# Optimization experiments

Measured on AMD Instinct MI355X. Metric: run time of the kernel, lower is better.

Reference implementation:

```python
"""One inference step of a 4-layer hybrid causal decoder trunk, run for a prompt group and a sample group that share every parameter array.

Layer l (sandwich RMSNorm around every sub-layer; post-norm output added to the residual):
  x += 0.5 * post(SwiGLU_a(pre(x)))                          (macaron half-step FFN #1)
  even l: x += post(W_out[ B*conv3(C*h) | pool_mix(u) ])     (A short gated conv || B multi-scale pooling)
          with [h | C | B | u] = W_in pre(x)  (one combined input projection)
  odd  l: x += post(W_o SWA_GQA_sinks(pre(x)))               (C: sliding-window GQA, T5 relative bias, sinks)
  x += 0.5 * post(SwiGLU_b(pre(x)))                          (macaron half-step FFN #2)

Inputs:
  x_prompt   (BATCH, SEQ, D_MODEL)          positions 0..SEQ-1
  x_sample   (DEC_BATCH, DEC_SEQ, D_MODEL)  positions PAST_LEN..PAST_LEN+DEC_SEQ-1
  state_conv (N_EVEN, DEC_BATCH, CONV_K-1, D_CONV)       last 2 conv-input rows (C*h) per even layer
  state_pool (N_EVEN, DEC_BATCH, POOL_CTX, D_POOL)       last 15 pooling-input rows (u) per even layer
  cache_k    (N_ODD, DEC_BATCH, KV_BUF, N_KV_HEADS, HEAD_DIM)  last KV_BUF keys per odd layer
  cache_v    (N_ODD, DEC_BATCH, KV_BUF, N_KV_HEADS, HEAD_DIM)  last KV_BUF values per odd layer
  followed by the weights.

Returns (y_prompt, y_sample,
         conv_prompt (N_EVEN, BATCH, 2, D_CONV), pool_prompt (N_EVEN, BATCH, 15, D_POOL),
         k_prompt (N_ODD, BATCH, KV_BUF, N_KV_HEADS, HEAD_DIM), v_prompt (same),
         conv_sample (N_EVEN, DEC_BATCH, 2, D_CONV), pool_sample (N_EVEN, DEC_BATCH, 15, D_POOL),
         k_sample (N_ODD, DEC_BATCH, KV_BUF, N_KV_HEADS, HEAD_DIM), v_sample (same))
with y_prompt (BATCH, SEQ, D_MODEL) and y_sample (DEC_BATCH, DEC_SEQ, D_MODEL).
"""
import math
import jax, jax.numpy as jnp
from jax import lax

D_MODEL = 2048
BATCH = 4
SEQ = 2048
DEPTH = 4
DEC_BATCH = 32
DEC_SEQ = 8
PAST_LEN = 16384

N_EVEN = (DEPTH + 1) // 2
N_ODD = DEPTH // 2
D_FF = ((8 * D_MODEL // 3 + 127) // 128) * 128
D_CONV = D_MODEL // 2
CONV_K = 3
D_POOL = D_MODEL // 2
POOL_WINDOWS = (2, 4, 8, 16)
N_POOL_GROUPS = len(POOL_WINDOWS)
POOL_GW = D_POOL // N_POOL_GROUPS
POOL_CTX = max(POOL_WINDOWS) - 1
HEAD_DIM = 64
N_HEADS = D_MODEL // HEAD_DIM
N_KV_HEADS = N_HEADS // 8
GQ = N_HEADS // N_KV_HEADS
WINDOW = 128
BLOCK = WINDOW
KV_BUF = min(WINDOW, PAST_LEN)
ATTN_SCALE = HEAD_DIM ** -0.5
N_BUCKETS = 32
MAX_DISTANCE = 128
EPS = 1e-6
NEG = -1e30


def rms_norm(x, g):
    xf = x.astype(jnp.float32)
    y = xf * lax.rsqrt(jnp.mean(xf * xf, axis=-1, keepdims=True) + EPS)
    return (y * g.astype(jnp.float32)).astype(x.dtype)


def swiglu(x, w_in, w_out):
    gate, up = jnp.split(x @ w_in, 2, axis=-1)
    return (jax.nn.silu(gate) * up) @ w_out


def short_conv(v, ctx, w):
    L = v.shape[1]
    ext = jnp.concatenate([ctx.astype(v.dtype), v], axis=1)
    y = w[0] * ext[:, 0:L]
    for k in range(1, CONV_K):
        y = y + w[k] * ext[:, k:k + L]
    return y, ext[:, -(CONV_K - 1):]


def pool_mix(u, ctx, p0, w_grp, scale):
    N, L, _ = u.shape
    ext = jnp.concatenate([ctx.astype(u.dtype), u], axis=1)
    extf = ext.astype(jnp.float32)
    cs = jnp.concatenate([jnp.zeros((N, 1, D_POOL), jnp.float32), jnp.cumsum(extf, axis=1)], axis=1)
    end = cs[:, POOL_CTX + 1:POOL_CTX + 1 + L]
    pos = p0 + jnp.arange(L)
    uf = u.astype(jnp.float32)
    outs = []
    for gi, w in enumerate(POOL_WINDOWS):
        c0, c1 = gi * POOL_GW, (gi + 1) * POOL_GW
        start = cs[:, POOL_CTX + 1 - w:POOL_CTX + 1 - w + L, c0:c1]
        cnt = jnp.minimum(w, pos + 1).astype(jnp.float32)[None, :, None]
        outs.append((end[..., c0:c1] - start) / cnt - uf[..., c0:c1])
    d = jnp.stack(outs, axis=2).astype(u.dtype)
    y = jnp.einsum('nlgc,gcd->nlgd', d, w_grp).reshape(N, L, D_POOL)
    return y * scale, ext[:, -POOL_CTX:]


def t5_bucket(dist):
    max_exact = N_BUCKETS // 2
    n = jnp.maximum(dist, 0)
    ratio = jnp.log(jnp.maximum(n, 1).astype(jnp.float32) / max_exact) / math.log(MAX_DISTANCE / max_exact)
    large = jnp.minimum(max_exact + (ratio * (N_BUCKETS - max_exact)).astype(jnp.int32), N_BUCKETS - 1)
    return jnp.where(n < max_exact, n, large)


def sink_attend(q, k, v, dist, valid, sinks, rel_bias):
    Qn, Sn = dist.shape
    s = jnp.einsum('nbqkgd,nbskd->nbkgqs', q, k, preferred_element_type=jnp.float32) * ATTN_SCALE
    bias = rel_bias[t5_bucket(dist)].astype(jnp.float32)
    s = s + bias.transpose(2, 0, 1).reshape(N_KV_HEADS, GQ, Qn, Sn)
    s = jnp.where(valid[None, :, None, None], s, NEG)
    sink = sinks.astype(jnp.float32).reshape(N_KV_HEADS, GQ)[:, :, None, None]
    m = jnp.maximum(jnp.max(s, axis=-1, keepdims=True), sink)
    p = jnp.exp(s - m)
    p = p / (jnp.sum(p, axis=-1, keepdims=True) + jnp.exp(sink - m))
    return jnp.einsum('nbkgqs,nbskd->nbqkgd', p.astype(v.dtype), v)


def attn_prompt(q, k, v, sinks, rel_bias):
    N, L = q.shape[:2]
    nb = L // BLOCK
    qb = q.reshape(N, nb, BLOCK, N_KV_HEADS, GQ, HEAD_DIM)

    def band(t):
        tb = t.reshape(N, nb, BLOCK, N_KV_HEADS, HEAD_DIM)
        prev = jnp.concatenate([jnp.zeros_like(tb[:, :1]), tb[:, :-1]], axis=1)
        return jnp.concatenate([prev, tb], axis=2)

    qi = jnp.arange(BLOCK)[:, None]
    sj = jnp.arange(2 * BLOCK)[None, :]
    dist = BLOCK + qi - sj
    blk = jnp.arange(nb)[:, None, None]
    valid = (dist >= 0) & (dist <= WINDOW) & ((blk - 1) * BLOCK + sj >= 0)
    o = sink_attend(qb, band(k), band(v), dist, valid, sinks, rel_bias)
    return o.reshape(N, L, N_HEADS * HEAD_DIM)


def attn_sample(q, k, v, k_ctx, v_ctx, sinks, rel_bias):
    N, L = q.shape[:2]
    W = k_ctx.shape[1]
    kk = jnp.concatenate([k_ctx.astype(k.dtype), k], axis=1)
    vv = jnp.concatenate([v_ctx.astype(v.dtype), v], axis=1)
    qi = jnp.arange(L)[:, None]
    sj = jnp.arange(W + L)[None, :]
    dist = qi + W - sj
    valid = ((dist >= 0) & (dist <= WINDOW))[None]
    o = sink_attend(q.reshape(N, 1, L, N_KV_HEADS, GQ, HEAD_DIM), kk[:, None], vv[:, None],
                    dist, valid, sinks, rel_bias)
    return o.reshape(N, L, N_HEADS * HEAD_DIM), kk[:, -W:], vv[:, -W:]


def _trunk(x, conv_ctx, pool_ctx, k_ctx, v_ctx, p0, prompt, norm_g, w_ffn_in, w_ffn_out,
           w_mix_in, conv_w, pool_w, pool_scale, w_mix_out, w_qkv, w_o, attn_sinks, rel_bias):
    new_conv, new_pool, new_k, new_v = [], [], [], []
    for i in range(DEPTH):
        g = norm_g[i]
        x = x + 0.5 * rms_norm(swiglu(rms_norm(x, g[0]), w_ffn_in[i, 0], w_ffn_out[i, 0]), g[1])
        h = rms_norm(x, g[2])
        j = i // 2
        if i % 2 == 0:
            z = h @ w_mix_in[j]
            hc, gc, gb, u = jnp.split(z, [D_CONV, 2 * D_CONV, 3 * D_CONV], axis=-1)
            yc, cc = short_conv(gc * hc, conv_ctx[j], conv_w[j])
            yp, pc = pool_mix(u, pool_ctx[j], p0, pool_w[j], pool_scale[j])
            mix = jnp.concatenate([gb * yc, yp], axis=-1) @ w_mix_out[j]
            new_conv.append(cc)
            new_pool.append(pc)
        else:
            n, l = h.shape[:2]
            q, k, v = jnp.split(h @ w_qkv[j], [N_HEADS * HEAD_DIM, (N_HEADS + N_KV_HEADS) * HEAD_DIM], axis=-1)
            k = k.reshape(n, l, N_KV_HEADS, HEAD_DIM)
            v = v.reshape(n, l, N_KV_HEADS, HEAD_DIM)
            if prompt:
                att = attn_prompt(q, k, v, attn_sinks[j], rel_bias)
                kc, vc = k[:, -KV_BUF:], v[:, -KV_BUF:]
            else:
                att, kc, vc = attn_sample(q, k, v, k_ctx[j], v_ctx[j], attn_sinks[j], rel_bias)
            mix = att @ w_o[j]
            new_k.append(kc)
            new_v.append(vc)
        x = x + rms_norm(mix, g[3])
        x = x + 0.5 * rms_norm(swiglu(rms_norm(x, g[4]), w_ffn_in[i, 1], w_ffn_out[i, 1]), g[5])
    return x, jnp.stack(new_conv), jnp.stack(new_pool), jnp.stack(new_k), jnp.stack(new_v)


def setup_inputs(seed: int = 0) -> dict:
    key = jax.random.key(seed)
    ks = jax.random.split(key, 18)

    def nrm(k, shape, scale):
        return jax.random.normal(k, shape, jnp.float32) * scale

    return {
        "x_prompt": nrm(ks[0], (BATCH, SEQ, D_MODEL), 1.0),
        "x_sample": nrm(ks[1], (DEC_BATCH, DEC_SEQ, D_MODEL), 1.0),
        "state_conv": nrm(ks[2], (N_EVEN, DEC_BATCH, CONV_K - 1, D_CONV), 1.0),
        "state_pool": nrm(ks[3], (N_EVEN, DEC_BATCH, POOL_CTX, D_POOL), 1.0),
        "cache_k": nrm(ks[4], (N_ODD, DEC_BATCH, KV_BUF, N_KV_HEADS, HEAD_DIM), 1.0),
        "cache_v": nrm(ks[5], (N_ODD, DEC_BATCH, KV_BUF, N_KV_HEADS, HEAD_DIM), 1.0),
        "norm_g": 1.0 + nrm(ks[6], (DEPTH, 6, D_MODEL), 0.05),
        "w_ffn_in": nrm(ks[7], (DEPTH, 2, D_MODEL, 2 * D_FF), D_MODEL ** -0.5),
        "w_ffn_out": nrm(ks[8], (DEPTH, 2, D_FF, D_MODEL), D_FF ** -0.5),
        "w_mix_in": nrm(ks[9], (N_EVEN, D_MODEL, 3 * D_CONV + D_POOL), D_MODEL ** -0.5),
        "conv_w": nrm(ks[10], (N_EVEN, CONV_K, D_CONV), CONV_K ** -0.5),
        "pool_w": nrm(ks[11], (N_EVEN, N_POOL_GROUPS, POOL_GW, POOL_GW), POOL_GW ** -0.5),
        "pool_scale": 1.0 + nrm(ks[12], (N_EVEN, D_POOL), 0.1),
        "w_mix_out": nrm(ks[13], (N_EVEN, D_CONV + D_POOL, D_MODEL), (D_CONV + D_POOL) ** -0.5),
        "w_qkv": nrm(ks[14], (N_ODD, D_MODEL, (N_HEADS + 2 * N_KV_HEADS) * HEAD_DIM), D_MODEL ** -0.5),
        "w_o": nrm(ks[15], (N_ODD, N_HEADS * HEAD_DIM, D_MODEL), (N_HEADS * HEAD_DIM) ** -0.5),
        "attn_sinks": nrm(ks[16], (N_ODD, N_HEADS), 0.5),
        "rel_bias": nrm(ks[17], (N_BUCKETS, N_HEADS), 0.5),
    }


def reference(x_prompt, x_sample, state_conv, state_pool, cache_k, cache_v, norm_g, w_ffn_in,
              w_ffn_out, w_mix_in, conv_w, pool_w, pool_scale, w_mix_out, w_qkv, w_o,
              attn_sinks, rel_bias):
    nbp = x_prompt.shape[0]
    conv0 = jnp.zeros((N_EVEN, nbp, CONV_K - 1, D_CONV), x_prompt.dtype)
    pool0 = jnp.zeros((N_EVEN, nbp, POOL_CTX, D_POOL), x_prompt.dtype)
    y_prompt, conv_p, pool_p, k_p, v_p = _trunk(
        x_prompt, conv0, pool0, None, None, 0, True, norm_g, w_ffn_in, w_ffn_out,
        w_mix_in, conv_w, pool_w, pool_scale, w_mix_out, w_qkv, w_o, attn_sinks, rel_bias)
    y_sample, conv_s, pool_s, k_s, v_s = _trunk(
        x_sample, state_conv, state_pool, cache_k, cache_v, PAST_LEN, False, norm_g, w_ffn_in,
        w_ffn_out, w_mix_in, conv_w, pool_w, pool_scale, w_mix_out, w_qkv, w_o, attn_sinks, rel_bias)
    return (y_prompt, y_sample, conv_p, pool_p, k_p, v_p, conv_s, pool_s, k_s, v_s)
```

## Files before the change

### kernel.hip

```cpp
#include <hip/hip_runtime.h>
#include <cstdio>
#include <cstdint>

#define LAS __attribute__((address_space(3)))
#define GAS __attribute__((address_space(1)))

namespace pg8 {
typedef unsigned short bf16_t;
typedef short bf16x8 __attribute__((ext_vector_type(8)));
typedef float f32x4 __attribute__((ext_vector_type(4)));
typedef float f32x2 __attribute__((ext_vector_type(2)));
typedef unsigned u32x4 __attribute__((ext_vector_type(4)));
constexpr int BM = 256, BK = 64, HALF = 128, HTB = HALF * BK * 2, STAGE_BYTES = 8 * HTB, NXCD = 8, WGM = 8;

__host__ __device__ __forceinline__ int lds_byte(int r, int c) { const int st = (r >> 4) * 2 + (c >> 5), rr = r & 15, cc = c & 31, ob = rr * 64 + cc * 2; return st * 1024 + (ob ^ (((ob >> 9) & 1) << 5)); }
__host__ __device__ __forceinline__ void stage_rc(int b, int& R, int& C) { const int st = b / 1024, sb = b % 1024, swz = sb ^ (((sb >> 9) & 1) << 5); R = (st >> 1) * 16 + swz / 64; C = (st & 1) * 32 + (swz % 64) / 2; }
__host__ __device__ __forceinline__ int perm32(int rho) { const int n = rho >> 4, i = rho & 15; return 8 * (i >> 2) + 4 * n + (i & 3); }

struct Unit { int pm, pn; };
struct Gemm { const bf16_t* A; const bf16_t* Bt; int M, N, K, lda, ldb, a_grp; };

struct StaticOrder {
    int nM, nN, nwg, G, c;
    __host__ __device__ void init(int M, int N, int G_, int c_) { nM = M / BM; nN = N / BM; nwg = nM * nN; G = G_; c = c_; }
    __host__ __device__ bool next(int i, Unit& u) const {
        const long L = (long)i * G + c; if (L >= nwg) return false;
        int wgid = (int)L; { const int q = nwg / NXCD, r = nwg % NXCD, xcd = wgid % NXCD, off = wgid / NXCD; wgid = (xcd < r ? xcd * (q + 1) : r * (q + 1) + (xcd - r) * q) + off; }
        const int nig = WGM * nN, gid = wgid / nig, fm = gid * WGM, gsz = (nM - fm) < WGM ? (nM - fm) : WGM;
        u.pm = fm + ((wgid % nig) % gsz); u.pn = (wgid % nig) / gsz; return true;
    }
    __device__ __forceinline__ void a_ready(const Unit&) const {}
    __device__ __forceinline__ void done(const Unit&) const {}
};

__device__ __forceinline__ unsigned cvt_pk_bf16(float lo, float hi) { unsigned r; asm volatile("v_cvt_pk_bf16_f32 %0, %1, %2" : "=v"(r) : "v"(lo), "v"(hi)); return r; }
// ... 49 lines not shown
                *(u32x4*)rowp = w; }
    }
};

template <class Epi, class Sched, bool ALIGN_EPI = false, bool SP2 = false>
__device__ __forceinline__ void gemm_phase(LAS unsigned char* lds, const Gemm g, const Sched& S, const Epi& E) {
    int tid = threadIdx.x; asm volatile("" : "+v"(tid));
    const int wid = __builtin_amdgcn_readfirstlane(tid >> 6), lane = tid & 63, wr = wid >> 2, wc = wid & 3, fr = lane & 15, fq = lane >> 4;
    const int K = g.K, nt = K / BK;
    unsigned voffA[2], voffB[2];
#pragma unroll
    for (int i = 0; i < 2; ++i) { int R, C; stage_rc(tid * 16 + i * 8192, R, C); const int Rb = Epi::PERM ? ((R & ~31) + perm32(R & 31)) : R;
        voffA[i] = (unsigned)(R * g.lda + C) * 2u; voffB[i] = (unsigned)(Rb * g.ldb + C) * 2u; }
    const size_t kstep = (size_t)(BK * 2);
    const size_t hstepA = (size_t)HALF * g.lda * 2, hstepB = (size_t)HALF * g.ldb * 2;
    const size_t tstepA = 2 * hstepA, tstepB = 2 * hstepB;
    const unsigned ldsw = (unsigned)wid * 1024u;
    const int aoff = lds_byte(wr * 64 + fr, fq * 8), boff = lds_byte(wc * 32 + fr, fq * 8);
#define PG8_SA(b, h) (((b) * 2 + (h)) * HTB)
#define PG8_SB(b, h) ((4 + (b) * 2 + (h)) * HTB)
#define PG8_STAGE(bufoff, gbase, voff) do { _Pragma("unroll") for (int _i = 0; _i < 2; ++_i) \
        __builtin_amdgcn_global_load_lds((const unsigned*)((const char*)(gbase) + (voff)[_i]), (LAS unsigned*)(lds + (bufoff) + ldsw + _i * 8192), 16, 0, 0); } while (0)
#define PG8_LDA(dst, b, h) do { _Pragma("unroll") for (int m = 0; m < 4; ++m) _Pragma("unroll") for (int k = 0; k < 2; ++k) dst[m][k] = *(const LAS bf16x8*)(lds + PG8_SA(b, h) + aoff + m * 2048 + k * 1024); } while (0)
#define PG8_LDB(dst, b, h) do { _Pragma("unroll") for (int n = 0; n < 2; ++n) _Pragma("unroll") for (int k = 0; k < 2; ++k) dst[n][k] = *(const LAS bf16x8*)(lds + PG8_SB(b, h) + boff + n * 2048 + k * 1024); } while (0)
#define PG8_MMA(ai, bj, At, Bt) do { __builtin_amdgcn_s_setprio(1); _Pragma("unroll") for (int m = 0; m < 4; ++m) _Pragma("unroll") for (int n = 0; n < 2; ++n) _Pragma("unroll") for (int k = 0; k < 2; ++k) \
        acc[ai][bj][m][n] = __builtin_amdgcn_mfma_f32_16x16x32_bf16(Bt[n][k], At[m][k], acc[ai][bj][m][n], 0, 0, 0); __builtin_amdgcn_s_setprio(0); } while (0)
#define PG8_WAIT_V(n) asm volatile("s_waitcnt vmcnt(" #n ")" ::: "memory")
#define PG8_WAIT_L(n) asm volatile("s_waitcnt lgkmcnt(" #n ")" ::: "memory")
#define PG8_BAR __builtin_amdgcn_s_barrier()
#define PG8_SCHED __builtin_amdgcn_sched_barrier(0)
    Unit cur, nxt; int ui = 0;
    if (!S.next(0, cur)) return;
    f32x4 acc[2][2][4][2];
#pragma unroll
    for (int a = 0; a < 2; ++a)
#pragma unroll
        for (int b = 0; b < 2; ++b)
#pragma unroll
            for (int m = 0; m < 4; ++m)
#pragma unroll
                for (int n = 0; n < 2; ++n) acc[a][b][m][n] = (f32x4){0.f, 0.f, 0.f, 0.f};
    bf16x8 At[4][2], B0[2][2], B1[2][2];
    const char* cA = (const char*)g.A + (size_t)cur.pm * tstepA + (size_t)cur.pn * g.a_grp * 2; const char* cB = (const char*)g.Bt + (size_t)cur.pn * tstepB;
    S.a_ready(cur);
    if constexpr (SP2) {
        PG8_STAGE(PG8_SB(0, 0), cB, voffB); PG8_STAGE(PG8_SB(0, 1), cB + hstepB, voffB); PG8_STAGE(PG8_SA(0, 0), cA, voffA); PG8_STAGE(PG8_SA(0, 1), cA + hstepA, voffA);
        if (wr == 1) PG8_BAR;
        PG8_WAIT_V(2); PG8_BAR;
        PG8_STAGE(PG8_SB(1, 0), cB + kstep, voffB); PG8_STAGE(PG8_SA(1, 0), cA + kstep, voffA); PG8_STAGE(PG8_SB(1, 1), cB + hstepB + kstep, voffB);
        PG8_WAIT_V(6); PG8_BAR;
    } else {
        PG8_STAGE(PG8_SB(0, 0), cB, voffB); PG8_STAGE(PG8_SA(0, 0), cA, voffA); PG8_STAGE(PG8_SB(0, 1), cB + hstepB, voffB); PG8_STAGE(PG8_SA(0, 1), cA + hstepA, voffA);
        if (wr == 1) PG8_BAR;
        PG8_WAIT_V(4); PG8_BAR;
        PG8_STAGE(PG8_SB(1, 0), cB + kstep, voffB); PG8_STAGE(PG8_SA(1, 0), cA + kstep, voffA); PG8_STAGE(PG8_SB(1, 1), cB + hstepB + kstep, voffB);
        PG8_WAIT_V(6); PG8_BAR;
    }
    for (;;) {
        const bool has_next = S.next(ui + 1, nxt);
        const char* nA = has_next ? (const char*)g.A + (size_t)nxt.pm * tstepA + (size_t)nxt.pn * g.a_grp * 2 : cA; const char* nB = has_next ? (const char*)g.Bt + (size_t)nxt.pn * tstepB : cB;
        for (int t = 0; t < nt; t += 2) {
            const bool last = (t == nt - 2);
            const char* a1 = cA + (size_t)(t + 1) * kstep;
            const char* a2 = last ? nA : cA + (size_t)(t + 2) * kstep; const char* b2 = last ? nB : cB + (size_t)(t + 2) * kstep;
            const char* a3 = a2 + kstep; const char* b3 = b2 + kstep;
            if (last && has_next) S.a_ready(nxt);
            if constexpr (SP2) {
            PG8_LDB(B0, 0, 0); PG8_LDB(B1, 0, 1); PG8_SCHED; PG8_LDA(At, 0, 0); PG8_STAGE(PG8_SA(1, 1), a1 + hstepA, voffA);
            PG8_WAIT_V(8); PG8_WAIT_L(0); PG8_BAR; PG8_MMA(0, 0, At, B0); PG8_MMA(0, 1, At, B1); PG8_BAR; PG8_SCHED;
            PG8_LDA(At, 0, 1); PG8_STAGE(PG8_SB(0, 0), b2, voffB); PG8_STAGE(PG8_SB(0, 1), b2 + hstepB, voffB); PG8_STAGE(PG8_SA(0, 0), a2, voffA);
            PG8_WAIT_V(8); PG8_WAIT_L(0); PG8_BAR; PG8_MMA(1, 0, At, B0); PG8_MMA(1, 1, At, B1); PG8_BAR; PG8_SCHED;
            PG8_LDB(B0, 1, 0); PG8_LDB(B1, 1, 1); PG8_SCHED; PG8_LDA(At, 1, 0); PG8_STAGE(PG8_SA(0, 1), a2 + hstepA, voffA);
            PG8_WAIT_V(8); PG8_WAIT_L(0); PG8_BAR; PG8_MMA(0, 0, At, B0); PG8_MMA(0, 1, At, B1); PG8_BAR; PG8_SCHED;
            PG8_LDA(At, 1, 1); PG8_STAGE(PG8_SB(1, 0), b3, voffB); PG8_STAGE(PG8_SB(1, 1), b3 + hstepB, voffB); PG8_STAGE(PG8_SA(1, 0), a3, voffA);
            PG8_WAIT_V(8); PG8_WAIT_L(0); PG8_BAR; PG8_MMA(1, 0, At, B0); PG8_MMA(1, 1, At, B1); PG8_BAR; PG8_SCHED;
// ... 45 lines not shown
#undef PG8_SCHED
}
}

typedef unsigned short bf16;
typedef unsigned v4u __attribute__((ext_vector_type(4)));
typedef unsigned v2u __attribute__((ext_vector_type(2)));
typedef float f32x4 __attribute__((ext_vector_type(4)));
typedef float f32x2 __attribute__((ext_vector_type(2)));
typedef float f32x16 __attribute__((ext_vector_type(16)));
typedef short bf16x8 __attribute__((ext_vector_type(8)));
typedef short s16x4 __attribute__((ext_vector_type(4)));

constexpr int NWAVES = 8;
constexpr int D = 2048, MP = 8192, MS = 256, M = MP + MS, DFF = 5504, NFF = 2 * DFF, NMIX = 4096, NQKV = 2560, DCV = 1024;
constexpr int SEQ = 2048, NB = 4, DB = 32, DS = 8, NHEAD = 32, NKVH = 4, HD = 64, KVB = 128, PCTX = 15;
constexpr float EPS = 1e-6f;
constexpr float LOG2E = 1.4426950408889634f;

constexpr size_t O_Y = 0, O_CONVP = (size_t)M * D, O_POOLP = O_CONVP + 2 * NB * 2 * DCV, O_KP = O_POOLP + 2 * NB * PCTX * DCV, O_VP = O_KP + 2 * NB * KVB * 256,
                 O_CONVS = O_VP + 2 * NB * KVB * 256, O_POOLS = O_CONVS + 2 * DB * 2 * DCV, O_KS = O_POOLS + 2 * DB * PCTX * DCV, O_VS = O_KS + 2 * DB * KVB * 256, O_END = O_VS + 2 * DB * KVB * 256;
static_assert(O_END == 23273472, "output size");

constexpr size_t MiB = 1u << 20;
constexpr size_t WS_CTL = 0, CTL_ZERO_BYTES = 1 * MiB;
constexpr size_t WS_HB = 2 * MiB;
constexpr size_t WS_ACT = 36 * MiB;
constexpr size_t WS_Y = 126 * MiB;
constexpr size_t WS_Z = 192 * MiB;
constexpr size_t WS_CAT = 258 * MiB;
constexpr size_t WS_DP = 292 * MiB;
constexpr size_t WS_W = 320 * MiB;
constexpr size_t SZ_FFNIN = (size_t)NFF * D, SZ_FFNOUT = (size_t)D * DFF, SZ_MIXIN = (size_t)NMIX * D, SZ_MIXOUT = (size_t)D * D, SZ_QKV = (size_t)NQKV * D, SZ_WO = (size_t)D * D, SZ_POOLW = 4 * 256 * 256;
constexpr size_t WO_FFNIN = 0, WO_FFNOUT = WO_FFNIN + 8 * SZ_FFNIN, WO_MIXIN = WO_FFNOUT + 8 * SZ_FFNOUT, WO_MIXOUT = WO_MIXIN + 2 * SZ_MIXIN, WO_QKV = WO_MIXOUT + 2 * SZ_MIXOUT,
                 WO_WO = WO_QKV + 2 * SZ_QKV, WO_POOLW = WO_WO + 2 * SZ_WO, WO_END = WO_POOLW + 2 * SZ_POOLW;
constexpr size_t WS_END = WS_W + WO_END * 2;
static_assert(WS_HB + (size_t)M * D * 2 <= WS_ACT && WS_ACT + (size_t)M * DFF * 2 <= WS_Y && WS_Y + (size_t)M * D * 4 <= WS_Z && WS_Z + (size_t)M * NMIX * 2 <= WS_CAT && WS_CAT + (size_t)M * D * 2 <= WS_DP && WS_DP + (size_t)M * DCV * 2 <= WS_W, "ws map");
constexpr int CW_BAR = 4096;

constexpr int RING_BYTES = 135168;
constexpr int LDSCTL_OFF = RING_BYTES, MISC_OFF = LDSCTL_OFF + 320;
constexpr int LDS_BYTES = 147456;
static_assert(MISC_OFF + 128 <= LDS_BYTES, "LDS map");

#define LDS_WAIT() asm volatile("s_waitcnt lgkmcnt(0)" ::: "memory")
#define VM_WAIT() asm volatile("s_waitcnt vmcnt(0)" ::: "memory")
__device__ __forceinline__ unsigned f2bf(float f) { unsigned u = __builtin_bit_cast(unsigned, f); return (u + 0x7fffu + ((u >> 16) & 1u)) >> 16; }
__device__ __forceinline__ unsigned pk2(float lo, float hi) { return f2bf(lo) | (f2bf(hi) << 16); }
__device__ __forceinline__ float bf_lo(unsigned w) { return __builtin_bit_cast(float, w << 16); }
__device__ __forceinline__ float bf_hi(unsigned w) { return __builtin_bit_cast(float, w & 0xffff0000u); }

#define XB_TMO      128
// ... 52 lines not shown
        } else {
            XB_SPIN(xb_ld(&bar[XB_XGEN(bx)]) == gen, bar);
            __builtin_amdgcn_fence(__ATOMIC_ACQUIRE, "agent");
            asm volatile("s_waitcnt vmcnt(0)" ::: "memory");
        }
    }
    __syncthreads();
}

__device__ __forceinline__ float wave_sum(float v) {
#pragma unroll
    for (int o = 1; o < 64; o <<= 1) v += __shfl_xor(v, o);
    return v;
}

__device__ __forceinline__ void tr_item(const float* __restrict__ src, int sld, bf16* __restrict__ dst, int K, int k0, LAS float* scr, int lane) {
    const GAS float* s = (const GAS float*)src + (size_t)(k0 + (lane >> 4)) * sld + (lane & 15) * 4;
    f32x4 v[16];
#pragma unroll
    for (int it = 0; it < 16; ++it) v[it] = *(const GAS f32x4*)(s + (size_t)(4 * it) * sld);
#pragma unroll
    for (int it = 0; it < 16; ++it) { LAS float* w = scr + ((lane >> 4) + 4 * it) * 65 + (lane & 15) * 4; w[0] = v[it].x; w[1] = v[it].y; w[2] = v[it].z; w[3] = v[it].w; }
    LDS_WAIT(); asm volatile("" ::: "memory");
    const int c = lane >> 3, n1 = lane & 7;
#pragma unroll
    for (int jj = 0; jj < 8; ++jj) { const int n = n1 + 8 * jj; const LAS float* r = scr + (8 * c) * 65 + n;
        v4u o; o.x = pk2(r[0], r[65]); o.y = pk2(r[2 * 65], r[3 * 65]); o.z = pk2(r[4 * 65], r[5 * 65]); o.w = pk2(r[6 * 65], r[7 * 65]);
        *(GAS v4u*)(dst + (size_t)n * K + k0 + 8 * c) = o; }
    LDS_WAIT(); asm volatile("" ::: "memory");
}

// ... 5 lines not shown
              IT_QKV = 2 * (D / 64) * (NQKV / 64), IT_WO = IT_MIXOUT, IT_POOLW = 8 * 4 * 4;
constexpr int IT_TOTAL = IT_FFNIN + IT_FFNOUT + IT_MIXIN + IT_MIXOUT + IT_QKV + IT_WO + IT_POOLW;

__device__ __forceinline__ void prologue(CArgs* ap, LAS unsigned char* lds, int gw, int NGW, int wave, int lane) {
    struct { const float* in[18]; float* out; unsigned char* ws; } a;
    a.in[0] = ap->in[0]; a.in[1] = ap->in[1]; a.in[6] = ap->in[6]; a.in[7] = ap->in[7]; a.in[8] = ap->in[8]; a.in[9] = ap->in[9]; a.in[11] = ap->in[11]; a.in[13] = ap->in[13]; a.in[14] = ap->in[14]; a.in[15] = ap->in[15]; a.out = ap->out; a.ws = ap->ws;
    LAS float* scr = (LAS float*)(lds + wave * 16640);
    bf16* W = (bf16*)(a.ws + WS_W);
    for (int it = gw; it < IT_TOTAL; it += NGW) {
        int r = it;
        if (r < IT_FFNIN) { constexpr int per = (D / 64) * (NFF / 64), nbn = NFF / 64; const int mat = r / per, rr = r % per, kb = rr / nbn, nb = rr % nbn;
            const int n0 = nb * 64, tile = n0 >> 8, w = n0 & 255, scol = (w < 128) ? tile * 128 + w : DFF + tile * 128 + (w - 128);
            tr_item(a.in[7] + (size_t)mat * D * NFF + scol, NFF, W + WO_FFNIN + (size_t)mat * SZ_FFNIN + (size_t)n0 * D, D, kb * 64, scr, lane); continue; }
        r -= IT_FFNIN;
        if (r < IT_FFNOUT) { constexpr int per = (DFF / 64) * (D / 64), nbn = D / 64; const int mat = r / per, rr = r % per, kb = rr / nbn, nb = rr % nbn;
            tr_item(a.in[8] + (size_t)mat * DFF * D + nb * 64, D, W + WO_FFNOUT + (size_t)mat * SZ_FFNOUT + (size_t)(nb * 64) * DFF, DFF, kb * 64, scr, lane); continue; }
        r -= IT_FFNOUT;
        if (r < IT_MIXIN) { constexpr int per = (D / 64) * (NMIX / 64), nbn = NMIX / 64; const int mat = r / per, rr = r % per, kb = rr / nbn, nb = rr % nbn;
            tr_item(a.in[9] + (size_t)mat * D * NMIX + nb * 64, NMIX, W + WO_MIXIN + (size_t)mat * SZ_MIXIN + (size_t)(nb * 64) * D, D, kb * 64, scr, lane); continue; }
        r -= IT_MIXIN;
        if (r < IT_MIXOUT) { constexpr int per = (D / 64) * (D / 64), nbn = D / 64; const int mat = r / per, rr = r % per, kb = rr / nbn, nb = rr % nbn;
            tr_item(a.in[13] + (size_t)mat * D * D + nb * 64, D, W + WO_MIXOUT + (size_t)mat * SZ_MIXOUT + (size_t)(nb * 64) * D, D, kb * 64, scr, lane); continue; }
        r -= IT_MIXOUT;
        if (r < IT_QKV) { constexpr int per = (D / 64) * (NQKV / 64), nbn = NQKV / 64; const int mat = r / per, rr = r % per, kb = rr / nbn, nb = rr % nbn;
            tr_item(a.in[14] + (size_t)mat * D * NQKV + nb * 64, NQKV, W + WO_QKV + (size_t)mat * SZ_QKV + (size_t)(nb * 64) * D, D, kb * 64, scr, lane); continue; }
        r -= IT_QKV;
        if (r < IT_WO) { constexpr int per = (D / 64) * (D / 64), nbn = D / 64; const int mat = r / per, rr = r % per, kb = rr / nbn, nb = rr % nbn;
            tr_item(a.in[15] + (size_t)mat * D * D + nb * 64, D, W + WO_WO + (size_t)mat * SZ_WO + (size_t)(nb * 64) * D, D, kb * 64, scr, lane); continue; }
        r -= IT_WO;
        { const int mat = r >> 4, rr = r & 15, kb = rr >> 2, nb = rr & 3;
            tr_item(a.in[11] + (size_t)mat * 65536 + nb * 64, 256, W + WO_POOLW + (size_t)mat * 65536 + (size_t)(nb * 64) * 256, 256, kb * 64, scr, lane); }
    }
    const GAS f32x4* g4 = (const GAS f32x4*)a.in[6];
    for (int row = gw; row < M; row += NGW) {
        const float* xr = row < MP ? a.in[0] + (size_t)row * D : a.in[1] + (size_t)(row - MP) * D;
        const GAS f32x4* x4 = (const GAS f32x4*)xr + lane;
        f32x4 v[8]; float ss = 0.f;
#pragma unroll
        for (int j = 0; j < 8; ++j) { v[j] = x4[64 * j]; ss += (v[j].x * v[j].x + v[j].y * v[j].y) + (v[j].z * v[j].z + v[j].w * v[j].w); }
        const float rs = 1.0f / sqrtf(wave_sum(ss) * (1.f / D) + EPS);
        GAS f32x4* xo = (GAS f32x4*)(a.out + (size_t)row * D) + lane;
        GAS v2u* ho = (GAS v2u*)((bf16*)(a.ws + WS_HB) + (size_t)row * D) + lane;
#pragma unroll
        for (int j = 0; j < 8; ++j) { xo[64 * j] = v[j]; const f32x4 g = g4[lane + 64 * j];
            v2u o; o.x = pk2(v[j].x * rs * g.x, v[j].y * rs * g.y); o.y = pk2(v[j].z * rs * g.z, v[j].w * rs * g.w); ho[64 * j] = o; }
    }
}

__device__ __forceinline__ void norm_phase(const float* Y, float* X, bf16* HB, float sc, const float* ga, const float* gb, int gw, int NGW, int lane) {
    const GAS f32x4* ga4 = (const GAS f32x4*)ga; const GAS f32x4* gb4 = (const GAS f32x4*)gb;
    for (int row = gw; row < M; row += NGW) {
        const GAS f32x4* y4 = (const GAS f32x4*)(Y + (size_t)row * D) + lane;
        GAS f32x4* x4 = (GAS f32x4*)(X + (size_t)row * D) + lane;
        f32x4 y[8], x[8]; float ss = 0.f;
#pragma unroll
        for (int j = 0; j < 8; ++j) { y[j] = y4[64 * j]; x[j] = x4[64 * j]; }
#pragma unroll
        for (int j = 0; j < 8; ++j) ss += (y[j].x * y[j].x + y[j].y * y[j].y) + (y[j].z * y[j].z + y[j].w * y[j].w);
        const float r1 = sc / sqrtf(wave_sum(ss) * (1.f / D) + EPS);
        float s2 = 0.f;
#pragma unroll
        for (int j = 0; j < 8; ++j) { const f32x4 g = ga4[lane + 64 * j]; x[j] = x[j] + y[j] * g * r1; x4[64 * j] = x[j];
            s2 += (x[j].x * x[j].x + x[j].y * x[j].y) + (x[j].z * x[j].z + x[j].w * x[j].w); }
        if (gb) {
            const float r2 = 1.0f / sqrtf(wave_sum(s2) * (1.f / D) + EPS);
            GAS v2u* ho = (GAS v2u*)(HB + (size_t)row * D) + lane;
#pragma unroll
            for (int j = 0; j < 8; ++j) { const f32x4 g = gb4[lane + 64 * j];
                v2u o; o.x = pk2(x[j].x * r2 * g.x, x[j].y * r2 * g.y); o.y = pk2(x[j].z * r2 * g.z, x[j].w * r2 * g.w); ho[64 * j] = o; }
        }
    }
}

__device__ __forceinline__ unsigned ldz(const bf16* Zb, unsigned off) { return *(const GAS unsigned*)((const GAS char*)Zb + off); }
__device__ __forceinline__ void convpool_phase(CArgs* ap, int j, int bid, int G, int tid) {
    const bf16* Z = (const bf16*)(ap->ws + WS_Z); bf16* CAT = (bf16*)(ap->ws + WS_CAT); bf16* DP = (bf16*)(ap->ws + WS_DP);
    const int c = 2 * tid, gi = tid >> 7, w = 2 << gi;
    const float* cw = ap->in[10] + (size_t)j * 3 * DCV + c;
    const f32x2 w0 = *(const f32x2*)cw, w1 = *(const f32x2*)(cw + DCV), w2 = *(const f32x2*)(cw + 2 * DCV);
    float* out = ap->out;
    for (int u = bid; u < 256 + DB; u += G) {
        if (u < 256) {
            const int b = u >> 6, t0 = (u & 63) * 32; const int rb = b * SEQ;
            const bf16* Zb = Z + (size_t)rb * NMIX; bf16* Cb = CAT + (size_t)rb * D; bf16* Db = DP + (size_t)rb * DCV;
            f32x2 vm2 = {0.f, 0.f}, vm1 = {0.f, 0.f}, S = {0.f, 0.f};
// ... 187 lines not shown
    CArgs* ap0 = fresh_args();
    for (int u = tid; u < (LDS_BYTES - LDSCTL_OFF) / 4; u += NWAVES * 64) ((LAS unsigned*)(lds + LDSCTL_OFF))[u] = 0u;
    __syncthreads();
    XcdBarrier bar = xcd_barrier_post((unsigned*)(ap0->ws + WS_CTL) + CW_BAR, (volatile LAS unsigned*)(lds + MISC_OFF) + 8);
#define GRID_BAR() xcd_barrier(bar)
#define FRESH_TID() int tid_ = threadIdx.x; asm volatile("" : "+v"(tid_)); const int lane_ = tid_ & 63, wave_ = __builtin_amdgcn_readfirstlane(tid_ >> 6), gw_ = vcu * NWAVES + wave_; (void)lane_; (void)gw_

    prologue(ap0, lds, gw, NGW, wave, lane);
    GRID_BAR();

    for (int hl = 0; hl < 8; ++hl) {
        const int l = hl >> 1, f = hl & 1, j = l >> 1;
        const bool odd = (l & 1) != 0;
        {
            CArgs* ap = fresh_args(); unsigned char* ws = ap->ws;
            pg8::Gemm g{(const bf16*)(ws + WS_HB), (const bf16*)(ws + WS_W) + WO_FFNIN + (size_t)hl * SZ_FFNIN, M, NFF, D, D, D, 0}; pg8::StaticOrder S; S.init(M, NFF, G, bid);
            pg8::EpiSwiGLU E{(bf16*)(ws + WS_ACT), DFF};
            pg8::gemm_phase<pg8::EpiSwiGLU, pg8::StaticOrder, true, true>(lds, g, S, E);
        }
        GRID_BAR();
        {
            CArgs* ap = fresh_args(); unsigned char* ws = ap->ws;
            pg8::Gemm g{(const bf16*)(ws + WS_ACT), (const bf16*)(ws + WS_W) + WO_FFNOUT + (size_t)hl * SZ_FFNOUT, M, D, DFF, DFF, DFF, 0}; pg8::StaticOrder S; S.init(M, D, G, bid);
            pg8::EpiF32 E{(float*)(ws + WS_Y), D};
            pg8::gemm_phase<pg8::EpiF32, pg8::StaticOrder, true, true>(lds, g, S, E);
        }
        GRID_BAR();
        {
            CArgs* ap = fresh_args(); unsigned char* ws = ap->ws; const float* NG = ap->in[6];
            const float* ga = NG + (size_t)(l * 6 + (f ? 5 : 1)) * D;
            const float* gb = f == 0 ? NG + (size_t)(l * 6 + 2) * D : (l < 3 ? NG + (size_t)((l + 1) * 6) * D : nullptr);
            FRESH_TID();
            norm_phase((const float*)(ws + WS_Y), ap->out, (bf16*)(ws + WS_HB), 0.5f, ga, gb, gw_, NGW, lane_);
        }
        GRID_BAR();
        if (f == 0) {
            {
                CArgs* ap = fresh_args(); unsigned char* ws = ap->ws;
                const int N = odd ? NQKV : NMIX; const bf16* W = (const bf16*)(ws + WS_W);
                pg8::Gemm g{(const bf16*)(ws + WS_HB), odd ? W + WO_QKV + (size_t)j * SZ_QKV : W + WO_MIXIN + (size_t)j * SZ_MIXIN, M, N, D, D, D, 0}; pg8::StaticOrder S; S.init(M, N, G, bid);
                pg8::EpiBf16S E{(bf16*)(ws + WS_Z), N, nullptr, 0};
                pg8::gemm_phase<pg8::EpiBf16S, pg8::StaticOrder, true, true>(lds, g, S, E);
            }
            GRID_BAR();
            if (odd) {
                FRESH_TID();
                attention_phase(fresh_args(), lds, j, bid, G, tid_, wave_, lane_);
                GRID_BAR();
            } else {
                { FRESH_TID();
                  convpool_phase(fresh_args(), j, bid, G, tid_); }
                GRID_BAR();
                {
                    CArgs* ap = fresh_args(); unsigned char* ws = ap->ws;
                    pg8::Gemm g{(const bf16*)(ws + WS_DP), (const bf16*)(ws + WS_W) + WO_POOLW + (size_t)j * SZ_POOLW, M, DCV, 256, DCV, 256, 256}; pg8::StaticOrder S; S.init(M, DCV, G, bid);
                    pg8::EpiBf16S E{(bf16*)(ws + WS_CAT), D, ap->in[12] + (size_t)j * DCV, DCV};
                    pg8::gemm_phase<pg8::EpiBf16S, pg8::StaticOrder, true, true>(lds, g, S, E);
                }
                GRID_BAR();
            }
            {
                CArgs* ap = fresh_args(); unsigned char* ws = ap->ws; const bf16* W = (const bf16*)(ws + WS_W);
                pg8::Gemm g{(const bf16*)(ws + WS_CAT), odd ? W + WO_WO + (size_t)j * SZ_WO : W + WO_MIXOUT + (size_t)j * SZ_MIXOUT, M, D, D, D, D, 0}; pg8::StaticOrder S; S.init(M, D, G, bid);
                pg8::EpiF32 E{(float*)(ws + WS_Y), D};
                pg8::gemm_phase<pg8::EpiF32, pg8::StaticOrder, true, true>(lds, g, S, E);
            }
            GRID_BAR();
            {   CArgs* ap = fresh_args(); unsigned char* ws = ap->ws; const float* NG = ap->in[6];
                FRESH_TID();
                norm_phase((const float*)(ws + WS_Y), ap->out, (bf16*)(ws + WS_HB), 1.0f, NG + (size_t)(l * 6 + 3) * D, NG + (size_t)(l * 6 + 4) * D, gw_, NGW, lane_); }
            GRID_BAR();
        }
    }
}

extern "C" void kernel_launch(void* const* d_in, const int* in_sizes, int n_in, void* d_out, int out_size, void* d_ws, size_t ws_size, hipStream_t stream) {
    static int grid = 0;
    if (grid == 0) {
        if (n_in != 18 || out_size != (int)O_END || ws_size < WS_END) { fprintf(stderr, "kernel_launch: unexpected shapes (n_in %d, out %d, ws %zu; need ws >= %zu)\n", n_in, out_size, ws_size, (size_t)WS_END); grid = -1; return; }
        int dev = 0, cus = 0, per_cu = 0;
        if (hipGetDevice(&dev) != hipSuccess || hipDeviceGetAttribute(&cus, hipDeviceAttributeMultiprocessorCount, dev) != hipSuccess) { grid = -1; return; }
        if (hipFuncSetAttribute((const void*)mega_fwd, hipFuncAttributeMaxDynamicSharedMemorySize, LDS_BYTES) != hipSuccess) { fprintf(stderr, "kernel_launch: hipFuncSetAttribute failed\n"); grid = -1; return; }
        if (hipOccupancyMaxActiveBlocksPerMultiprocessor(&per_cu, (const void*)mega_fwd, NWAVES * 64, LDS_BYTES) != hipSuccess || per_cu < 1)
            fprintf(stderr, "kernel_launch: occupancy query reports %d\n", per_cu);
        (void)hipGetLastError();
// ... 10 lines not shown
```

Measured before the change: 6.365 ms.

## Split-K the 256 sample rows of the down-projection GEMMs, reducing partials in norm

The output-projection GEMMs (FFN down and mix/attn out) now handle the 8192 prompt rows as before. The 256 sample rows get a separate split-K GEMM whose K slices each write fp32 partials to a new workspace region, and the following norm phase sums those partials. The FFN inner dimension is padded from 5504 to 5632 with zeroed tails so the K slices divide evenly. The Gemm descriptor gains generic per-tile strides to express this. The aim is more parallel work for the small sample M tile, at the cost of extra partial-sum traffic and a second GEMM launch inside each phase.

```diff
diff --git a/kernel.hip b/kernel.hip
--- a/kernel.hip
+++ b/kernel.hip
@@ -18,7 +18,8 @@
 __host__ __device__ __forceinline__ int perm32(int rho) { const int n = rho >> 4, i = rho & 15; return 8 * (i >> 2) + 4 * n + (i & 3); }
 
 struct Unit { int pm, pn; };
-struct Gemm { const bf16_t* A; const bf16_t* Bt; int M, N, K, lda, ldb, a_grp; };
+struct Gemm { const bf16_t* A; const bf16_t* Bt; int K, lda, ldb; size_t a_pm, a_pn, b_pn, b_pm; };
+__device__ __forceinline__ Gemm plain_gemm(const bf16_t* A, const bf16_t* Bt, int K, int lda, int ldb) { return Gemm{A, Bt, K, lda, ldb, (size_t)BM * lda * 2, 0, (size_t)BM * ldb * 2, 0}; }
 
 struct StaticOrder {
     int nM, nN, nwg, G, c;
@@ -98,7 +99,6 @@
         voffA[i] = (unsigned)(R * g.lda + C) * 2u; voffB[i] = (unsigned)(Rb * g.ldb + C) * 2u; }
     const size_t kstep = (size_t)(BK * 2);
     const size_t hstepA = (size_t)HALF * g.lda * 2, hstepB = (size_t)HALF * g.ldb * 2;
-    const size_t tstepA = 2 * hstepA, tstepB = 2 * hstepB;
     const unsigned ldsw = (unsigned)wid * 1024u;
     const int aoff = lds_byte(wr * 64 + fr, fq * 8), boff = lds_byte(wc * 32 + fr, fq * 8);
 #define PG8_SA(b, h) (((b) * 2 + (h)) * HTB)
@@ -125,7 +125,7 @@
 #pragma unroll
                 for (int n = 0; n < 2; ++n) acc[a][b][m][n] = (f32x4){0.f, 0.f, 0.f, 0.f};
     bf16x8 At[4][2], B0[2][2], B1[2][2];
-    const char* cA = (const char*)g.A + (size_t)cur.pm * tstepA + (size_t)cur.pn * g.a_grp * 2; const char* cB = (const char*)g.Bt + (size_t)cur.pn * tstepB;
+    const char* cA = (const char*)g.A + (size_t)cur.pm * g.a_pm + (size_t)cur.pn * g.a_pn; const char* cB = (const char*)g.Bt + (size_t)cur.pn * g.b_pn + (size_t)cur.pm * g.b_pm;
     S.a_ready(cur);
     if constexpr (SP2) {
         PG8_STAGE(PG8_SB(0, 0), cB, voffB); PG8_STAGE(PG8_SB(0, 1), cB + hstepB, voffB); PG8_STAGE(PG8_SA(0, 0), cA, voffA); PG8_STAGE(PG8_SA(0, 1), cA + hstepA, voffA);
@@ -142,7 +142,7 @@
     }
     for (;;) {
         const bool has_next = S.next(ui + 1, nxt);
-        const char* nA = has_next ? (const char*)g.A + (size_t)nxt.pm * tstepA + (size_t)nxt.pn * g.a_grp * 2 : cA; const char* nB = has_next ? (const char*)g.Bt + (size_t)nxt.pn * tstepB : cB;
+        const char* nA = has_next ? (const char*)g.A + (size_t)nxt.pm * g.a_pm + (size_t)nxt.pn * g.a_pn : cA; const char* nB = has_next ? (const char*)g.Bt + (size_t)nxt.pn * g.b_pn + (size_t)nxt.pm * g.b_pm : cB;
         for (int t = 0; t < nt; t += 2) {
             const bool last = (t == nt - 2);
             const char* a1 = cA + (size_t)(t + 1) * kstep;
@@ -218,6 +218,8 @@
 
 constexpr int NWAVES = 8;
 constexpr int D = 2048, MP = 8192, MS = 256, M = MP + MS, DFF = 5504, NFF = 2 * DFF, NMIX = 4096, NQKV = 2560, DCV = 1024;
+constexpr int DFFP = 5632;
+constexpr int NSL_FFN = DFFP / 256, NSL_MIX = D / 256;
 constexpr int SEQ = 2048, NB = 4, DB = 32, DS = 8, NHEAD = 32, NKVH = 4, HD = 64, KVB = 128, PCTX = 15;
 constexpr float EPS = 1e-6f;
 constexpr float LOG2E = 1.4426950408889634f;
@@ -230,16 +232,17 @@
 constexpr size_t WS_CTL = 0, CTL_ZERO_BYTES = 1 * MiB;
 constexpr size_t WS_HB = 2 * MiB;
 constexpr size_t WS_ACT = 36 * MiB;
-constexpr size_t WS_Y = 126 * MiB;
-constexpr size_t WS_Z = 192 * MiB;
-constexpr size_t WS_CAT = 258 * MiB;
-constexpr size_t WS_DP = 292 * MiB;
-constexpr size_t WS_W = 320 * MiB;
-constexpr size_t SZ_FFNIN = (size_t)NFF * D, SZ_FFNOUT = (size_t)D * DFF, SZ_MIXIN = (size_t)NMIX * D, SZ_MIXOUT = (size_t)D * D, SZ_QKV = (size_t)NQKV * D, SZ_WO = (size_t)D * D, SZ_POOLW = 4 * 256 * 256;
+constexpr size_t WS_Y = 128 * MiB;
+constexpr size_t WS_Z = 194 * MiB;
+constexpr size_t WS_CAT = 260 * MiB;
+constexpr size_t WS_DP = 294 * MiB;
+constexpr size_t WS_YP = 312 * MiB;
+constexpr size_t WS_W = 360 * MiB;
+constexpr size_t SZ_FFNIN = (size_t)NFF * D, SZ_FFNOUT = (size_t)D * DFFP, SZ_MIXIN = (size_t)NMIX * D, SZ_MIXOUT = (size_t)D * D, SZ_QKV = (size_t)NQKV * D, SZ_WO = (size_t)D * D, SZ_POOLW = 4 * 256 * 256;
 constexpr size_t WO_FFNIN = 0, WO_FFNOUT = WO_FFNIN + 8 * SZ_FFNIN, WO_MIXIN = WO_FFNOUT + 8 * SZ_FFNOUT, WO_MIXOUT = WO_MIXIN + 2 * SZ_MIXIN, WO_QKV = WO_MIXOUT + 2 * SZ_MIXOUT,
                  WO_WO = WO_QKV + 2 * SZ_QKV, WO_POOLW = WO_WO + 2 * SZ_WO, WO_END = WO_POOLW + 2 * SZ_POOLW;
 constexpr size_t WS_END = WS_W + WO_END * 2;
-static_assert(WS_HB + (size_t)M * D * 2 <= WS_ACT && WS_ACT + (size_t)M * DFF * 2 <= WS_Y && WS_Y + (size_t)M * D * 4 <= WS_Z && WS_Z + (size_t)M * NMIX * 2 <= WS_CAT && WS_CAT + (size_t)M * D * 2 <= WS_DP && WS_DP + (size_t)M * DCV * 2 <= WS_W, "ws map");
+static_assert(WS_HB + (size_t)M * D * 2 <= WS_ACT && WS_ACT + (size_t)M * DFFP * 2 <= WS_Y && WS_Y + (size_t)M * D * 4 <= WS_Z && WS_Z + (size_t)M * NMIX * 2 <= WS_CAT && WS_CAT + (size_t)M * D * 2 <= WS_DP && WS_DP + (size_t)M * DCV * 2 <= WS_YP && WS_YP + (size_t)NSL_FFN * 256 * D * 4 <= WS_W, "ws map");
 constexpr int CW_BAR = 4096;
 
 constexpr int RING_BYTES = 135168;
@@ -322,7 +325,7 @@
     return v;
 }
 
-__device__ __forceinline__ void tr_item(const float* __restrict__ src, int sld, bf16* __restrict__ dst, int K, int k0, LAS float* scr, int lane) {
+__device__ __forceinline__ void tr_item(const float* __restrict__ src, int sld, bf16* __restrict__ dst, int K  , int k0, LAS float* scr, int lane) {
     const GAS float* s = (const GAS float*)src + (size_t)(k0 + (lane >> 4)) * sld + (lane & 15) * 4;
     f32x4 v[16];
 #pragma unroll
@@ -358,7 +361,7 @@
             tr_item(a.in[7] + (size_t)mat * D * NFF + scol, NFF, W + WO_FFNIN + (size_t)mat * SZ_FFNIN + (size_t)n0 * D, D, kb * 64, scr, lane); continue; }
         r -= IT_FFNIN;
         if (r < IT_FFNOUT) { constexpr int per = (DFF / 64) * (D / 64), nbn = D / 64; const int mat = r / per, rr = r % per, kb = rr / nbn, nb = rr % nbn;
-            tr_item(a.in[8] + (size_t)mat * DFF * D + nb * 64, D, W + WO_FFNOUT + (size_t)mat * SZ_FFNOUT + (size_t)(nb * 64) * DFF, DFF, kb * 64, scr, lane); continue; }
+            tr_item(a.in[8] + (size_t)mat * DFF * D + nb * 64, D, W + WO_FFNOUT + (size_t)mat * SZ_FFNOUT + (size_t)(nb * 64) * DFFP, DFFP, kb * 64, scr, lane); continue; }
         r -= IT_FFNOUT;
         if (r < IT_MIXIN) { constexpr int per = (D / 64) * (NMIX / 64), nbn = NMIX / 64; const int mat = r / per, rr = r % per, kb = rr / nbn, nb = rr % nbn;
             tr_item(a.in[9] + (size_t)mat * D * NMIX + nb * 64, NMIX, W + WO_MIXIN + (size_t)mat * SZ_MIXIN + (size_t)(nb * 64) * D, D, kb * 64, scr, lane); continue; }
@@ -375,6 +378,9 @@
         { const int mat = r >> 4, rr = r & 15, kb = rr >> 2, nb = rr & 3;
             tr_item(a.in[11] + (size_t)mat * 65536 + nb * 64, 256, W + WO_POOLW + (size_t)mat * 65536 + (size_t)(nb * 64) * 256, 256, kb * 64, scr, lane); }
     }
+    for (int r = gw * 4 + (lane >> 4); r < 8 * D + M; r += NGW * 4) {
+        bf16* p = r < 8 * D ? W + WO_FFNOUT + (size_t)r * DFFP + DFF : (bf16*)(a.ws + WS_ACT) + (size_t)(r - 8 * D) * DFFP + DFF;
+        *(GAS v4u*)(p + (lane & 15) * 8) = (v4u){0u, 0u, 0u, 0u}; }
     const GAS f32x4* g4 = (const GAS f32x4*)a.in[6];
     for (int row = gw; row < M; row += NGW) {
         const float* xr = row < MP ? a.in[0] + (size_t)row * D : a.in[1] + (size_t)(row - MP) * D;
@@ -391,28 +397,50 @@
     }
 }
 
-__device__ __forceinline__ void norm_phase(const float* Y, float* X, bf16* HB, float sc, const float* ga, const float* gb, int gw, int NGW, int lane) {
+__device__ __forceinline__ void norm_row(f32x4 (&y)[8], float* X, bf16* HB, float sc, const GAS f32x4* ga4, const GAS f32x4* gb4, int row, int lane) {
+    GAS f32x4* x4 = (GAS f32x4*)(X + (size_t)row * D) + lane;
+    f32x4 x[8]; float ss = 0.f;
+#pragma unroll
+    for (int j = 0; j < 8; ++j) x[j] = x4[64 * j];
+#pragma unroll
+    for (int j = 0; j < 8; ++j) ss += (y[j].x * y[j].x + y[j].y * y[j].y) + (y[j].z * y[j].z + y[j].w * y[j].w);
+    const float r1 = sc / sqrtf(wave_sum(ss) * (1.f / D) + EPS);
+    float s2 = 0.f;
+#pragma unroll
+    for (int j = 0; j < 8; ++j) { const f32x4 g = ga4[lane + 64 * j]; x[j] = x[j] + y[j] * g * r1; x4[64 * j] = x[j];
+        s2 += (x[j].x * x[j].x + x[j].y * x[j].y) + (x[j].z * x[j].z + x[j].w * x[j].w); }
+    if (gb4) {
+        const float r2 = 1.0f / sqrtf(wave_sum(s2) * (1.f / D) + EPS);
+        GAS v2u* ho = (GAS v2u*)(HB + (size_t)row * D) + lane;
+#pragma unroll
+        for (int j = 0; j < 8; ++j) { const f32x4 g = gb4[lane + 64 * j];
+            v2u o; o.x = pk2(x[j].x * r2 * g.x, x[j].y * r2 * g.y); o.y = pk2(x[j].z * r2 * g.z, x[j].w * r2 * g.w); ho[64 * j] = o; }
+    }
+}
+template <int NSL>
+__device__ __forceinline__ void norm_phase(const float* Y, const float* YP, float* X, bf16* HB, float sc, const float* ga, const float* gb, int gw, int NGW, int lane) {
     const GAS f32x4* ga4 = (const GAS f32x4*)ga; const GAS f32x4* gb4 = (const GAS f32x4*)gb;
-    for (int row = gw; row < M; row += NGW) {
+    if ((gw & 7) == 0) {
+        for (int r = gw >> 3; r < MS; r += (NGW >> 3)) {
+            const GAS f32x4* p4 = (const GAS f32x4*)(YP + (size_t)r * D) + lane;
+            f32x4 y[8];
+#pragma unroll
+            for (int j = 0; j < 8; ++j) { f32x4 pv[NSL];
+#pragma unroll
+                for (int i = 0; i < NSL; ++i) pv[i] = p4[(size_t)i * (256 * D / 4) + 64 * j];
+                f32x4 a = pv[0];
+#pragma unroll
+                for (int i = 1; i < NSL; ++i) a = a + pv[i];
+                y[j] = a; }
+            norm_row(y, X, HB, sc, ga4, gb4, MP + r, lane);
+        }
+    }
+    for (int row = gw; row < MP; row += NGW) {
         const GAS f32x4* y4 = (const GAS f32x4*)(Y + (size_t)row * D) + lane;
-        GAS f32x4* x4 = (GAS f32x4*)(X + (size_t)row * D) + lane;
-        f32x4 y[8], x[8]; float ss = 0.f;
-#pragma unroll
-        for (int j = 0; j < 8; ++j) { y[j] = y4[64 * j]; x[j] = x4[64 * j]; }
-#pragma unroll
-        for (int j = 0; j < 8; ++j) ss += (y[j].x * y[j].x + y[j].y * y[j].y) + (y[j].z * y[j].z + y[j].w * y[j].w);
-        const float r1 = sc / sqrtf(wave_sum(ss) * (1.f / D) + EPS);
-        float s2 = 0.f;
-#pragma unroll
-        for (int j = 0; j < 8; ++j) { const f32x4 g = ga4[lane + 64 * j]; x[j] = x[j] + y[j] * g * r1; x4[64 * j] = x[j];
-            s2 += (x[j].x * x[j].x + x[j].y * x[j].y) + (x[j].z * x[j].z + x[j].w * x[j].w); }
-        if (gb) {
-            const float r2 = 1.0f / sqrtf(wave_sum(s2) * (1.f / D) + EPS);
-            GAS v2u* ho = (GAS v2u*)(HB + (size_t)row * D) + lane;
-#pragma unroll
-            for (int j = 0; j < 8; ++j) { const f32x4 g = gb4[lane + 64 * j];
-                v2u o; o.x = pk2(x[j].x * r2 * g.x, x[j].y * r2 * g.y); o.y = pk2(x[j].z * r2 * g.z, x[j].w * r2 * g.w); ho[64 * j] = o; }
-        }
+        f32x4 y[8];
+#pragma unroll
+        for (int j = 0; j < 8; ++j) y[j] = y4[64 * j];
+        norm_row(y, X, HB, sc, ga4, gb4, row, lane);
     }
 }
 
@@ -630,16 +658,20 @@
         const bool odd = (l & 1) != 0;
         {
             CArgs* ap = fresh_args(); unsigned char* ws = ap->ws;
-            pg8::Gemm g{(const bf16*)(ws + WS_HB), (const bf16*)(ws + WS_W) + WO_FFNIN + (size_t)hl * SZ_FFNIN, M, NFF, D, D, D, 0}; pg8::StaticOrder S; S.init(M, NFF, G, bid);
-            pg8::EpiSwiGLU E{(bf16*)(ws + WS_ACT), DFF};
+            const pg8::Gemm g = pg8::plain_gemm((const bf16*)(ws + WS_HB), (const bf16*)(ws + WS_W) + WO_FFNIN + (size_t)hl * SZ_FFNIN, D, D, D); pg8::StaticOrder S; S.init(M, NFF, G, bid);
+            pg8::EpiSwiGLU E{(bf16*)(ws + WS_ACT), DFFP};
             pg8::gemm_phase<pg8::EpiSwiGLU, pg8::StaticOrder, true, true>(lds, g, S, E);
         }
         GRID_BAR();
         {
             CArgs* ap = fresh_args(); unsigned char* ws = ap->ws;
-            pg8::Gemm g{(const bf16*)(ws + WS_ACT), (const bf16*)(ws + WS_W) + WO_FFNOUT + (size_t)hl * SZ_FFNOUT, M, D, DFF, DFF, DFF, 0}; pg8::StaticOrder S; S.init(M, D, G, bid);
-            pg8::EpiF32 E{(float*)(ws + WS_Y), D};
-            pg8::gemm_phase<pg8::EpiF32, pg8::StaticOrder, true, true>(lds, g, S, E);
+            const bf16* Wo_ = (const bf16*)(ws + WS_W) + WO_FFNOUT + (size_t)hl * SZ_FFNOUT;
+            { const pg8::Gemm g = pg8::plain_gemm((const bf16*)(ws + WS_ACT), Wo_, DFF, DFFP, DFFP); pg8::StaticOrder S; S.init(MP, D, G, bid);
+              pg8::EpiF32 E{(float*)(ws + WS_Y), D};
+              pg8::gemm_phase<pg8::EpiF32, pg8::StaticOrder, true, true>(lds, g, S, E); }
+            { const pg8::Gemm g{(const bf16*)(ws + WS_ACT) + (size_t)MP * DFFP, Wo_, 256, DFFP, DFFP, 512, 0, (size_t)256 * DFFP * 2, 512}; pg8::StaticOrder S; S.init(NSL_FFN * 256, D, G, bid);
+              pg8::EpiF32 E{(float*)(ws + WS_YP), D};
+              pg8::gemm_phase<pg8::EpiF32, pg8::StaticOrder, true, true>(lds, g, S, E); }
         }
         GRID_BAR();
         {
@@ -647,14 +679,14 @@
             const float* ga = NG + (size_t)(l * 6 + (f ? 5 : 1)) * D;
             const float* gb = f == 0 ? NG + (size_t)(l * 6 + 2) * D : (l < 3 ? NG + (size_t)((l + 1) * 6) * D : nullptr);
             FRESH_TID();
-            norm_phase((const float*)(ws + WS_Y), ap->out, (bf16*)(ws + WS_HB), 0.5f, ga, gb, gw_, NGW, lane_);
+            norm_phase<NSL_FFN>((const float*)(ws + WS_Y), (const float*)(ws + WS_YP), ap->out, (bf16*)(ws + WS_HB), 0.5f, ga, gb, gw_, NGW, lane_);
         }
         GRID_BAR();
         if (f == 0) {
             {
                 CArgs* ap = fresh_args(); unsigned char* ws = ap->ws;
                 const int N = odd ? NQKV : NMIX; const bf16* W = (const bf16*)(ws + WS_W);
-                pg8::Gemm g{(const bf16*)(ws + WS_HB), odd ? W + WO_QKV + (size_t)j * SZ_QKV : W + WO_MIXIN + (size_t)j * SZ_MIXIN, M, N, D, D, D, 0}; pg8::StaticOrder S; S.init(M, N, G, bid);
+                const pg8::Gemm g = pg8::plain_gemm((const bf16*)(ws + WS_HB), odd ? W + WO_QKV + (size_t)j * SZ_QKV : W + WO_MIXIN + (size_t)j * SZ_MIXIN, D, D, D); pg8::StaticOrder S; S.init(M, N, G, bid);
                 pg8::EpiBf16S E{(bf16*)(ws + WS_Z), N, nullptr, 0};
                 pg8::gemm_phase<pg8::EpiBf16S, pg8::StaticOrder, true, true>(lds, g, S, E);
             }
@@ -669,7 +701,7 @@
                 GRID_BAR();
                 {
                     CArgs* ap = fresh_args(); unsigned char* ws = ap->ws;
-                    pg8::Gemm g{(const bf16*)(ws + WS_DP), (const bf16*)(ws + WS_W) + WO_POOLW + (size_t)j * SZ_POOLW, M, DCV, 256, DCV, 256, 256}; pg8::StaticOrder S; S.init(M, DCV, G, bid);
+                    const pg8::Gemm g{(const bf16*)(ws + WS_DP), (const bf16*)(ws + WS_W) + WO_POOLW + (size_t)j * SZ_POOLW, 256, DCV, 256, (size_t)256 * DCV * 2, 512, (size_t)256 * 256 * 2, 0}; pg8::StaticOrder S; S.init(M, DCV, G, bid);
                     pg8::EpiBf16S E{(bf16*)(ws + WS_CAT), D, ap->in[12] + (size_t)j * DCV, DCV};
                     pg8::gemm_phase<pg8::EpiBf16S, pg8::StaticOrder, true, true>(lds, g, S, E);
                 }
@@ -677,14 +709,18 @@
             }
             {
                 CArgs* ap = fresh_args(); unsigned char* ws = ap->ws; const bf16* W = (const bf16*)(ws + WS_W);
-                pg8::Gemm g{(const bf16*)(ws + WS_CAT), odd ? W + WO_WO + (size_t)j * SZ_WO : W + WO_MIXOUT + (size_t)j * SZ_MIXOUT, M, D, D, D, D, 0}; pg8::StaticOrder S; S.init(M, D, G, bid);
-                pg8::EpiF32 E{(float*)(ws + WS_Y), D};
-                pg8::gemm_phase<pg8::EpiF32, pg8::StaticOrder, true, true>(lds, g, S, E);
+                const bf16* Wm = odd ? W + WO_WO + (size_t)j * SZ_WO : W + WO_MIXOUT + (size_t)j * SZ_MIXOUT;
+                { const pg8::Gemm g = pg8::plain_gemm((const bf16*)(ws + WS_CAT), Wm, D, D, D); pg8::StaticOrder S; S.init(MP, D, G, bid);
+                  pg8::EpiF32 E{(float*)(ws + WS_Y), D};
+                  pg8::gemm_phase<pg8::EpiF32, pg8::StaticOrder, true, true>(lds, g, S, E); }
+                { const pg8::Gemm g{(const bf16*)(ws + WS_CAT) + (size_t)MP * D, Wm, 256, D, D, 512, 0, (size_t)256 * D * 2, 512}; pg8::StaticOrder S; S.init(NSL_MIX * 256, D, G, bid);
+                  pg8::EpiF32 E{(float*)(ws + WS_YP), D};
+                  pg8::gemm_phase<pg8::EpiF32, pg8::StaticOrder, true, true>(lds, g, S, E); }
             }
             GRID_BAR();
             {   CArgs* ap = fresh_args(); unsigned char* ws = ap->ws; const float* NG = ap->in[6];
                 FRESH_TID();
-                norm_phase((const float*)(ws + WS_Y), ap->out, (bf16*)(ws + WS_HB), 1.0f, NG + (size_t)(l * 6 + 3) * D, NG + (size_t)(l * 6 + 4) * D, gw_, NGW, lane_); }
+                norm_phase<NSL_MIX>((const float*)(ws + WS_Y), (const float*)(ws + WS_YP), ap->out, (bf16*)(ws + WS_HB), 1.0f, NG + (size_t)(l * 6 + 3) * D, NG + (size_t)(l * 6 + 4) * D, gw_, NGW, lane_); }
             GRID_BAR();
         }
     }
```

New measurement: 5.914 ms. -7.1%, faster.
